# Kernel tuning notes

Measured on AMD Instinct MI355X. Metric: run time of the kernel, lower is better.

Reference implementation:

```python
"""Hybrid chunk-causal streaming-encoder trunk (Griffin-style gated parallel merge).

Each of the DEPTH layers does the following:
  h = RMSNorm(x)
  one combined input projection h @ w_in, whose columns are split into
    A: short gated conv   (B, C, xin; 512 each, 8 channel groups of 64)
    B: gMLP spatial gate  (u | v; 512 each, 4 head groups of 128 channels, 128-position blocks)
    C: diff attention     (q, k: 4 heads x 2 x 64; v: 4 heads x 128)
    D: S5 diagonal SSM    (512 channels = 32 groups of 16, 64-dim complex state per group)
    gates: 4 x D_MODEL    (one per-channel sigmoid gate per branch)
  merged = sum_b sigmoid(gate_b) * (y_b @ w_br[b]);  x = x + merged @ w_o
  x = x + SwiGLU(RMSNorm(x))
Finally RMSNorm(x).
Every mixer is chunk-causal: frame t reads only its own CHUNK-frame chunk and earlier frames.
Inputs: x (BATCH, SEQ, D_MODEL) float32; parameters stacked on a leading DEPTH axis.
Output: (BATCH, SEQ, D_MODEL).
"""
import math
import jax, jax.numpy as jnp
from jax import lax
import numpy as np

D_MODEL = 1024
BATCH = 8
SEQ = 4096
DEPTH = 2

CHUNK = 64
BRANCH_WIDTH = 512
N_BRANCH = 4
CONV_WIDTH = 3
SG_CHUNK = 128
SG_GROUPS = 4
SG_GROUP_DIM = BRANCH_WIDTH // SG_GROUPS
ATT_HEADS = 4
ATT_QK_DIM = 64
ATT_V_DIM = 2 * ATT_QK_DIM
Q_BLOCK = 128
SSM_GROUP = 16
SSM_GROUPS = BRANCH_WIDTH // SSM_GROUP
SSM_STATE = 64
FFN_HIDDEN = -(-8 * D_MODEL // (3 * 256)) * 256

QK_COLS = ATT_HEADS * 2 * ATT_QK_DIM
V_COLS = ATT_HEADS * ATT_V_DIM
SPLIT_SIZES = [BRANCH_WIDTH, BRANCH_WIDTH, BRANCH_WIDTH,
               2 * BRANCH_WIDTH,
               QK_COLS, QK_COLS, V_COLS,
               BRANCH_WIDTH,
               N_BRANCH * D_MODEL]
IN_COLS = sum(SPLIT_SIZES)
SPLIT_POINTS = [int(p) for p in np.cumsum(SPLIT_SIZES)[:-1]]


def rmsnorm(x, g, eps=1e-6):
    xf = x.astype(jnp.float32)
    y = xf * lax.rsqrt(jnp.mean(xf * xf, axis=-1, keepdims=True) + eps)
    return (y * g.astype(jnp.float32)).astype(x.dtype)


def layernorm(x, g, b, eps=1e-5):
    xf = x.astype(jnp.float32)
    mu = jnp.mean(xf, axis=-1, keepdims=True)
    var = jnp.mean(jnp.square(xf - mu), axis=-1, keepdims=True)
    y = (xf - mu) * lax.rsqrt(var + eps)
    return (y * g.astype(jnp.float32) + b.astype(jnp.float32)).astype(x.dtype)


def short_conv_mixer(b_gate, c_gate, xin, conv_w, conv_b):
    '''y = B * causal_depthwise_conv3(C * xin); all (b, s, W).'''
    z = c_gate * xin
    z = lax.conv_general_dilated(
        z, conv_w[:, None, :], window_strides=(1,), padding=[(CONV_WIDTH - 1, 0)],
        dimension_numbers=('NWC', 'WIO', 'NWC'), feature_group_count=BRANCH_WIDTH)
    return b_gate * (z + conv_b)


def spatial_gating_mixer(z, sg_w, sg_b, ln_g, ln_b):
    '''gMLP: u * (W_s norm(v) + b) with per-group lower-triangular 128x128 W_s.'''
    z = jax.nn.gelu(z)
    u, v = jnp.split(z, 2, axis=-1)
    v = layernorm(v, ln_g, ln_b)
    bsz, s, _ = v.shape
    v = v.reshape(bsz, s // SG_CHUNK, SG_CHUNK, SG_GROUPS, SG_GROUP_DIM)
    tri = jnp.tril(jnp.ones((SG_CHUNK, SG_CHUNK), dtype=bool))
    w = jnp.where(tri, sg_w, jnp.zeros_like(sg_w))
    mixed = jnp.einsum('gts,bcsgd->bctgd', w, v) + sg_b.T[:, :, None]
    return u * mixed.reshape(bsz, s, BRANCH_WIDTH)


def diff_attention_mixer(q, k, v, lam_qk, subln_g, lam_init):
    '''Differential attention, block-causal chunk mask, NoPE, swept in 128-query blocks.'''
    bsz, s, _ = q.shape
    q = q.reshape(bsz, s, ATT_HEADS, 2, ATT_QK_DIM)
    k = k.reshape(bsz, s, ATT_HEADS, 2, ATT_QK_DIM)
    v = v.reshape(bsz, s, ATT_HEADS, ATT_V_DIM)
    lf = lam_qk.astype(jnp.float32)
    lam = jnp.exp(jnp.sum(lf[0] * lf[1])) - jnp.exp(jnp.sum(lf[2] * lf[3])) + lam_init
    scale = ATT_QK_DIM ** -0.5
    n_blocks = s // Q_BLOCK
    q_blocks = q.reshape(bsz, n_blocks, Q_BLOCK, ATT_HEADS, 2, ATT_QK_DIM).transpose(1, 0, 2, 3, 4, 5)
    key_chunk = jnp.arange(s) // CHUNK

    def attend(args):
        qb, blk = args
        q_chunk = (blk * Q_BLOCK + jnp.arange(Q_BLOCK)) // CHUNK
        allowed = key_chunk[None, :] <= q_chunk[:, None]
        sc = jnp.einsum('bqhmd,bkhmd->bhmqk', qb, k).astype(jnp.float32) * scale
        sc = jnp.where(allowed, sc, -jnp.inf)
        p = jax.nn.softmax(sc, axis=-1)
        attn = p[:, :, 0] - lam * p[:, :, 1]
        return jnp.einsum('bhqk,bkhd->bqhd', attn.astype(v.dtype), v)

    o = lax.map(attend, (q_blocks, jnp.arange(n_blocks)))
    o = o.transpose(1, 0, 2, 3, 4).reshape(bsz, s, ATT_HEADS, ATT_V_DIM)
    o = rmsnorm(o, subln_g, eps=1e-5) * (1.0 - lam_init)
    return o.reshape(bsz, s, BRANCH_WIDTH)


def _linear_recurrence_combine(earlier, later):
    ar1, ai1, br1, bi1 = earlier
    ar2, ai2, br2, bi2 = later
    return (ar2 * ar1 - ai2 * ai1,
            ar2 * ai1 + ai2 * ar1,
            ar2 * br1 - ai2 * bi1 + br2,
            ar2 * bi1 + ai2 * br1 + bi2)


def s5_mixer(u, a_re, a_im, log_dt, b_re, b_im, c_re, c_im, d_skip, w_glu, b_glu):
    '''S5: per group of 16 channels a 64-dim complex diagonal state (ZOH), associative scan,
    y = Re(C state) + D u, then GELU and GLU.'''
    dtype = u.dtype
    f32 = jnp.float32
    bsz, s, _ = u.shape
    uf = u.astype(f32).reshape(bsz, s, SSM_GROUPS, SSM_GROUP)
    a_re, a_im = a_re.astype(f32), a_im.astype(f32)
    b_re, b_im = b_re.astype(f32), b_im.astype(f32)
    c_re, c_im = c_re.astype(f32), c_im.astype(f32)
    dt = jnp.exp(log_dt.astype(f32))[:, None]
    mag = jnp.exp(dt * a_re)
    ab_re = mag * jnp.cos(dt * a_im)
    ab_im = mag * jnp.sin(dt * a_im)
    den = a_re * a_re + a_im * a_im
    nr, ni = ab_re - 1.0, ab_im
    coef_re = (nr * a_re + ni * a_im) / den
    coef_im = (ni * a_re - nr * a_im) / den
    bb_re = coef_re[..., None] * b_re - coef_im[..., None] * b_im
    bb_im = coef_re[..., None] * b_im + coef_im[..., None] * b_re
    bu_re = jnp.einsum('bsgh,gph->bsgp', uf, bb_re)
    bu_im = jnp.einsum('bsgh,gph->bsgp', uf, bb_im)
    a_seq_re = jnp.broadcast_to(ab_re, bu_re.shape)
    a_seq_im = jnp.broadcast_to(ab_im, bu_re.shape)
    _, _, x_re, x_im = lax.associative_scan(
        _linear_recurrence_combine, (a_seq_re, a_seq_im, bu_re, bu_im), axis=1)
    y = jnp.einsum('bsgp,ghp->bsgh', x_re, c_re) - jnp.einsum('bsgp,ghp->bsgh', x_im, c_im)
    y = y.reshape(bsz, s, BRANCH_WIDTH) + d_skip.astype(f32) * uf.reshape(bsz, s, BRANCH_WIDTH)
    y = jax.nn.gelu(y)
    y = y * jax.nn.sigmoid(y @ w_glu.astype(f32) + b_glu.astype(f32))
    return y.astype(dtype)


def setup_inputs(seed: int = 0) -> dict:
    key = jax.random.key(seed)
    ks = jax.random.split(key, 32)
    f32 = jnp.float32
    L, D, W = DEPTH, D_MODEL, BRANCH_WIDTH
    G, P, H = SSM_GROUPS, SSM_STATE, SSM_GROUP

    def nrm(k, shape, scale):
        return jax.random.normal(k, shape, f32) * scale

    n_idx = jnp.arange(P, dtype=f32)
    return {
        'x': nrm(ks[0], (BATCH, SEQ, D), 1.0),
        'g_mix': 1.0 + nrm(ks[1], (L, D), 0.02),
        'w_in': nrm(ks[2], (L, D, IN_COLS), D ** -0.5),
        'conv_w': nrm(ks[3], (L, CONV_WIDTH, W), CONV_WIDTH ** -0.5),
        'conv_b': nrm(ks[4], (L, W), 0.02),
        'sg_w': nrm(ks[5], (L, SG_GROUPS, SG_CHUNK, SG_CHUNK), SG_CHUNK ** -0.5),
        'sg_b': 1.0 + nrm(ks[6], (L, SG_GROUPS, SG_CHUNK), 0.02),
        'sg_ln_g': 1.0 + nrm(ks[7], (L, W), 0.02),
        'sg_ln_b': nrm(ks[8], (L, W), 0.02),
        'lam_qk': nrm(ks[9], (L, 4, ATT_QK_DIM), 0.1),
        'subln_g': 1.0 + nrm(ks[10], (L, ATT_V_DIM), 0.02),
        'ssm_a_re': -0.5 + nrm(ks[11], (L, G, P), 0.01),
        'ssm_a_im': jnp.pi * n_idx + nrm(ks[12], (L, G, P), 0.01),
        'ssm_log_dt': jax.random.uniform(ks[13], (L, G), f32, math.log(1e-3), math.log(1e-1)),
        'ssm_b_re': nrm(ks[14], (L, G, P, H), (2 * H) ** -0.5),
        'ssm_b_im': nrm(ks[15], (L, G, P, H), (2 * H) ** -0.5),
        'ssm_c_re': nrm(ks[16], (L, G, H, P), P ** -0.5),
        'ssm_c_im': nrm(ks[17], (L, G, H, P), P ** -0.5),
        'ssm_d': nrm(ks[18], (L, W), 0.5),
        'w_glu': nrm(ks[19], (L, W, W), W ** -0.5),
        'b_glu': nrm(ks[20], (L, W), 0.02),
        'w_br': nrm(ks[21], (L, N_BRANCH, W, D), W ** -0.5),
        'w_o': nrm(ks[22], (L, D, D), D ** -0.5),
        'g_ffn': 1.0 + nrm(ks[23], (L, D), 0.02),
        'w_ffn_gate': nrm(ks[24], (L, D, FFN_HIDDEN), D ** -0.5),
        'w_ffn_up': nrm(ks[25], (L, D, FFN_HIDDEN), D ** -0.5),
        'w_ffn_down': nrm(ks[26], (L, FFN_HIDDEN, D), FFN_HIDDEN ** -0.5),
        'g_final': 1.0 + nrm(ks[27], (D,), 0.02),
    }


def reference(x, g_mix, w_in, conv_w, conv_b, sg_w, sg_b, sg_ln_g, sg_ln_b, lam_qk, subln_g,
              ssm_a_re, ssm_a_im, ssm_log_dt, ssm_b_re, ssm_b_im, ssm_c_re, ssm_c_im, ssm_d,
              w_glu, b_glu, w_br, w_o, g_ffn, w_ffn_gate, w_ffn_up, w_ffn_down, g_final):
    bsz, s, _ = x.shape
    for l in range(DEPTH):
        lam_init = 0.8 - 0.6 * math.exp(-0.3 * l)
        h = rmsnorm(x, g_mix[l])
        proj = h @ w_in[l]
        a_b, a_c, a_x, b_uv, c_q, c_k, c_v, d_u, gate_logits = jnp.split(proj, SPLIT_POINTS, axis=-1)

        y_a = short_conv_mixer(a_b, a_c, a_x, conv_w[l], conv_b[l])
        y_b = spatial_gating_mixer(b_uv, sg_w[l], sg_b[l], sg_ln_g[l], sg_ln_b[l])
        y_c = diff_attention_mixer(c_q, c_k, c_v, lam_qk[l], subln_g[l], lam_init)
        y_d = s5_mixer(d_u, ssm_a_re[l], ssm_a_im[l], ssm_log_dt[l], ssm_b_re[l], ssm_b_im[l],
                       ssm_c_re[l], ssm_c_im[l], ssm_d[l], w_glu[l], b_glu[l])

        gates = jax.nn.sigmoid(gate_logits).reshape(bsz, s, N_BRANCH, D_MODEL)
        branches = (y_a, y_b, y_c, y_d)
        merged = gates[:, :, 0] * (branches[0] @ w_br[l, 0])
        for n in range(1, N_BRANCH):
            merged = merged + gates[:, :, n] * (branches[n] @ w_br[l, n])
        x = x + merged @ w_o[l]

        h = rmsnorm(x, g_ffn[l])
        x = x + (jax.nn.silu(h @ w_ffn_gate[l]) * (h @ w_ffn_up[l])) @ w_ffn_down[l]
    return rmsnorm(x, g_final)
```

## Files before the change

### kernel.hip

```cpp
#include <hip/hip_runtime.h>
#include <hip/hip_cooperative_groups.h>
#include <cstdio>
#include <cstdint>
#ifndef ONE_LAUNCH
#define ONE_LAUNCH 1
#endif
namespace cg = cooperative_groups;
typedef __bf16 mk_bf16x2_t __attribute__((ext_vector_type(2)));
typedef float mk_f32x2_t __attribute__((ext_vector_type(2)));
__device__ __forceinline__ unsigned mk_pk2(float lo, float hi) { mk_f32x2_t v = {lo, hi}; mk_bf16x2_t b = __builtin_convertvector(v, mk_bf16x2_t); return __builtin_bit_cast(unsigned, b); }
__device__ __forceinline__ float mk_lo(unsigned w) { return __uint_as_float(w << 16); }
__device__ __forceinline__ float mk_hi(unsigned w) { return __uint_as_float(w & 0xffff0000u); }
__device__ __forceinline__ float mk_sigm(float x) { return __builtin_amdgcn_rcpf(1.0f + __expf(-x)); }
__device__ __forceinline__ float mk_gelu(float x) { const float u = 1.5957691216f * (x + 0.044715f * x * x * x); return x * __builtin_amdgcn_rcpf(1.0f + __expf(-u)); }
namespace pg8 {
#define PG8_LAS __attribute__((address_space(3)))
typedef unsigned short bf16_t;
typedef short bf16x8 __attribute__((ext_vector_type(8)));
typedef float f32x4 __attribute__((ext_vector_type(4)));
typedef unsigned u32x4 __attribute__((ext_vector_type(4)));
constexpr int BM = 256, BK = 64, HALF = 128, HTB = HALF * BK * 2  , STAGE_BYTES = 8 * HTB, NXCD = 8, WGM = 8;

__host__ __device__ __forceinline__ int lds_byte(int r, int c) { const int st = (r >> 4) * 2 + (c >> 5), rr = r & 15, cc = c & 31, ob = rr * 64 + cc * 2; return st * 1024 + (ob ^ (((ob >> 9) & 1) << 5)); }
__host__ __device__ __forceinline__ void stage_rc(int b, int& R, int& C) { const int st = b / 1024, sb = b % 1024, swz = sb ^ (((sb >> 9) & 1) << 5); R = (st >> 1) * 16 + swz / 64; C = (st & 1) * 32 + (swz % 64) / 2; }
__host__ __device__ __forceinline__ int perm32(int rho) { const int n = rho >> 4, i = rho & 15; return 8 * (i >> 2) + 4 * n + (i & 3); }

struct Unit { int pm, pn; };
struct Gemm { const bf16_t* A; const bf16_t* Bt; int M, N, K; };

struct StaticOrder {
    int nM, nN, nwg, G, c;
    __host__ __device__ void init(int M, int N, int G_, int c_) { nM = M / BM; nN = N / BM; nwg = nM * nN; G = G_; c = c_; }
    __host__ __device__ bool next(int i, Unit& u) const {
        const long L = (long)i * G + c; if (L >= nwg) return false;
        int wgid = (int)L; { const int q = nwg / NXCD, r = nwg % NXCD, xcd = wgid % NXCD, off = wgid / NXCD; wgid = (xcd < r ? xcd * (q + 1) : r * (q + 1) + (xcd - r) * q) + off; }
        const int nig = WGM * nN, gid = wgid / nig, fm = gid * WGM, gsz = (nM - fm) < WGM ? (nM - fm) : WGM;
        u.pm = fm + ((wgid % nig) % gsz); u.pn = (wgid % nig) / gsz; return true;
    }
    __device__ __forceinline__ void a_ready(const Unit&) const {}
    __device__ __forceinline__ void done(const Unit&) const {}
};
typedef unsigned u32x2 __attribute__((ext_vector_type(2)));
constexpr int MK_TOK = 32768;
#define MK_EPI_LOOP_AM _Pragma("unroll") for (int ai = 0; ai < 2; ++ai) _Pragma("unroll") for (int m = 0; m < 4; ++m)
__device__ __forceinline__ u32x4 pack8(const f32x4 a, const f32x4 b) { u32x4 w; w.x = mk_pk2(a[0], a[1]); w.y = mk_pk2(a[2], a[3]); w.z = mk_pk2(b[0], b[1]); w.w = mk_pk2(b[2], b[3]); return w; }
__device__ __forceinline__ void unpack8(const u32x4 w, f32x4& a, f32x4& b) { a = (f32x4){mk_lo(w.x), mk_hi(w.x), mk_lo(w.y), mk_hi(w.y)}; b = (f32x4){mk_lo(w.z), mk_hi(w.z), mk_lo(w.w), mk_hi(w.w)}; }
__device__ __forceinline__ float rstd_of(float ss) { return rsqrtf(ss * (1.0f / 1024.0f) + 1e-6f); }

struct EpiProj { static constexpr bool PERM = true, AFTER_DRAIN = false; bf16_t* P; const float* rowss;
    __device__ __forceinline__ void operator()(const f32x4 (&acc)[2][2][4][2], const Unit& u, int wr, int wc, int fr, int fq) const {
        const int row0 = u.pm * BM + wr * 64 + fr;
        bf16_t* base = P + (size_t)(u.pn >> 1) * ((size_t)MK_TOK * 512) + (u.pn & 1) * 256 + wc * 32 + 8 * fq;
        MK_EPI_LOOP_AM { const int row = row0 + ai * HALF + m * 16; const float rs = rstd_of(rowss[row]); bf16_t* rp = base + (size_t)row * 512;
#pragma unroll
            for (int bj = 0; bj < 2; ++bj) *(u32x4*)(rp + bj * HALF) = pack8(acc[ai][bj][m][0] * rs, acc[ai][bj][m][1] * rs); }
    }
};
struct EpiVT { static constexpr bool PERM = true, AFTER_DRAIN = false; bf16_t* VT; const float* rowss;
    __device__ __forceinline__ void operator()(const f32x4 (&acc)[2][2][4][2], const Unit& u, int wr, int wc, int fr, int fq) const {
        const int row0 = u.pm * BM + wr * 64 + fr, col0 = u.pn * BM + wc * 32 + 8 * fq;
        f32x4 rs[2][2];
#pragma unroll
        for (int bj = 0; bj < 2; ++bj)
#pragma unroll
            for (int n = 0; n < 2; ++n) { const f32x4 s = *(const f32x4*)(rowss + col0 + bj * HALF + 4 * n); rs[bj][n] = (f32x4){rstd_of(s[0]), rstd_of(s[1]), rstd_of(s[2]), rstd_of(s[3])}; }
        MK_EPI_LOOP_AM { const int row = row0 + ai * HALF + m * 16; bf16_t* rp = VT + (size_t)row * MK_TOK + col0;
#pragma unroll
            for (int bj = 0; bj < 2; ++bj) *(u32x4*)(rp + bj * HALF) = pack8(acc[ai][bj][m][0] * rs[bj][0], acc[ai][bj][m][1] * rs[bj][1]); }
    }
};
struct EpiGlu { static constexpr bool PERM = true, AFTER_DRAIN = false; const bf16_t* YG; bf16_t* O; const float* bias;
    __device__ __forceinline__ void operator()(const f32x4 (&acc)[2][2][4][2], const Unit& u, int wr, int wc, int fr, int fq) const {
        const int row0 = u.pm * BM + wr * 64 + fr, col0 = u.pn * BM + wc * 32 + 8 * fq;
        f32x4 bv[2][2];
#pragma unroll
        for (int bj = 0; bj < 2; ++bj)
#pragma unroll
            for (int n = 0; n < 2; ++n) bv[bj][n] = *(const f32x4*)(bias + col0 + bj * HALF + 4 * n);
        MK_EPI_LOOP_AM { const int row = row0 + ai * HALF + m * 16; const size_t off = (size_t)row * 512 + col0;
#pragma unroll
            for (int bj = 0; bj < 2; ++bj) { f32x4 y0, y1; unpack8(*(const u32x4*)(YG + off + bj * HALF), y0, y1);
                f32x4 a0 = acc[ai][bj][m][0] + bv[bj][0], a1 = acc[ai][bj][m][1] + bv[bj][1];
#pragma unroll
                for (int j = 0; j < 4; ++j) { y0[j] *= mk_sigm(a0[j]); y1[j] *= mk_sigm(a1[j]); }
                *(u32x4*)(O + off + bj * HALF) = pack8(y0, y1); } }
    }
};
struct EpiGate { static constexpr bool PERM = true, AFTER_DRAIN = false; bf16_t* GS; const float* rowss;
    __device__ __forceinline__ void operator()(const f32x4 (&acc)[2][2][4][2], const Unit& u, int wr, int wc, int fr, int fq) const {
        const int row0 = u.pm * BM + wr * 64 + fr, col0 = u.pn * BM + wc * 32 + 8 * fq;
        MK_EPI_LOOP_AM { const int row = row0 + ai * HALF + m * 16; const float rs = rstd_of(rowss[row]); const size_t off = (size_t)row * 1024 + col0;
#pragma unroll
            for (int bj = 0; bj < 2; ++bj) { f32x4 a0 = acc[ai][bj][m][0] * rs, a1 = acc[ai][bj][m][1] * rs;
#pragma unroll
                for (int j = 0; j < 4; ++j) { a0[j] = mk_sigm(a0[j]); a1[j] = mk_sigm(a1[j]); }
                *(u32x4*)(GS + off + bj * HALF) = pack8(a0, a1); } }
    }
};
template <bool FIRST> struct EpiBr { static constexpr bool PERM = true, AFTER_DRAIN = false; const bf16_t* GS; bf16_t* MG;
    __device__ __forceinline__ void operator()(const f32x4 (&acc)[2][2][4][2], const Unit& u, int wr, int wc, int fr, int fq) const {
        const int row0 = u.pm * BM + wr * 64 + fr, col0 = u.pn * BM + wc * 32 + 8 * fq;
        MK_EPI_LOOP_AM { const int row = row0 + ai * HALF + m * 16; const size_t off = (size_t)row * 1024 + col0;
#pragma unroll
            for (int bj = 0; bj < 2; ++bj) { f32x4 g0, g1; unpack8(*(const u32x4*)(GS + off + bj * HALF), g0, g1);
                f32x4 v0 = g0 * acc[ai][bj][m][0], v1 = g1 * acc[ai][bj][m][1];
                if (!FIRST) { f32x4 p0, p1; unpack8(*(const u32x4*)(MG + off + bj * HALF), p0, p1); v0 += p0; v1 += p1; }
                *(u32x4*)(MG + off + bj * HALF) = pack8(v0, v1); } }
    }
};
struct EpiResid { static constexpr bool PERM = false, AFTER_DRAIN = false; const float* xold; float* out; bf16_t* xb; float* rowss_next;
    __device__ __forceinline__ void operator()(const f32x4 (&acc)[2][2][4][2], const Unit& u, int wr, int wc, int fr, int fq) const {
        const int row0 = u.pm * BM + wr * 64 + fr, col0 = u.pn * BM + wc * 32 + 4 * fq;
        MK_EPI_LOOP_AM { const int row = row0 + ai * HALF + m * 16; const size_t off = (size_t)row * 1024 + col0; float ss = 0.f;
#pragma unroll
            for (int bj = 0; bj < 2; ++bj)
#pragma unroll
                for (int n = 0; n < 2; ++n) { const size_t o = off + bj * HALF + n * 16; const f32x4 xn = *(const f32x4*)(xold + o) + acc[ai][bj][m][n];
                    *(f32x4*)(out + o) = xn; u32x2 w; w.x = mk_pk2(xn[0], xn[1]); w.y = mk_pk2(xn[2], xn[3]); *(u32x2*)(xb + o) = w;
                    ss += (xn[0] * xn[0] + xn[1] * xn[1]) + (xn[2] * xn[2] + xn[3] * xn[3]); }
            ss += __shfl_xor(ss, 16); ss += __shfl_xor(ss, 32);
            if (fq == 0) __hip_atomic_fetch_add(rowss_next + row, ss, __ATOMIC_RELAXED, __HIP_MEMORY_SCOPE_AGENT); }
    }
};
struct EpiFfnUp { static constexpr bool PERM = true, AFTER_DRAIN = false; bf16_t* H; const float* rowss;
    __device__ __forceinline__ void operator()(const f32x4 (&acc)[2][2][4][2], const Unit& u, int wr, int wc, int fr, int fq) const {
        const int row0 = u.pm * BM + wr * 64 + fr, col0 = u.pn * HALF + wc * 32 + 8 * fq;
        MK_EPI_LOOP_AM { const int row = row0 + ai * HALF + m * 16; const float rs = rstd_of(rowss[row]);
            f32x4 g0 = acc[ai][0][m][0] * rs, g1 = acc[ai][0][m][1] * rs, u0 = acc[ai][1][m][0] * rs, u1 = acc[ai][1][m][1] * rs;
#pragma unroll
            for (int j = 0; j < 4; ++j) { g0[j] = g0[j] * mk_sigm(g0[j]) * u0[j]; g1[j] = g1[j] * mk_sigm(g1[j]) * u1[j]; }
            *(u32x4*)(H + (size_t)row * 2816 + col0) = pack8(g0, g1); }
    }
};
template <class Epi, class Sched, bool ALIGN_EPI = true, bool SP2 = true>
__device__ __forceinline__ void gemm_phase(PG8_LAS unsigned char* lds, const Gemm g, const Sched& S, const Epi& E) {
    int tid_l = threadIdx.x; asm volatile("" : "+v"(tid_l)); const int tid = tid_l, wid = __builtin_amdgcn_readfirstlane(tid >> 6), lane = tid & 63, wr = wid >> 2, wc = wid & 3, fr = lane & 15, fq = lane >> 4;
    const int K = g.K, nt = K / BK;
    unsigned voffA[2], voffB[2];
#pragma unroll
    for (int i = 0; i < 2; ++i) { int R, C; stage_rc(tid * 16 + i * 8192, R, C); const int Rb = Epi::PERM ? ((R & ~31) + perm32(R & 31)) : R;
        voffA[i] = (unsigned)(R * K + C) * 2u; voffB[i] = (unsigned)(Rb * K + C) * 2u; }
    const size_t kstep = (size_t)(BK * 2);
    const size_t hstep = (size_t)HALF * K * 2;
    const size_t tstep = 2 * hstep;
    const unsigned ldsw = (unsigned)wid * 1024u;
    const int aoff = lds_byte(wr * 64 + fr, fq * 8), boff = lds_byte(wc * 32 + fr, fq * 8);
#define PG8_SA(b, h) (((b) * 2 + (h)) * HTB)
#define PG8_SB(b, h) ((4 + (b) * 2 + (h)) * HTB)
#define PG8_STAGE(bufoff, gbase, voff) do { _Pragma("unroll") for (int _i = 0; _i < 2; ++_i) \
        __builtin_amdgcn_global_load_lds((const unsigned*)((const char*)(gbase) + (voff)[_i]), (PG8_LAS unsigned*)(lds + (bufoff) + ldsw + _i * 8192), 16, 0, 0); } while (0)
// ... 88 lines not shown
    PG8_BAR;
    if constexpr (Epi::AFTER_DRAIN) { E.fused(acc, cur, wr, wc, fr, fq, lds, wid, lane); S.done(cur); }
#undef PG8_SA
#undef PG8_SB
#undef PG8_STAGE
#undef PG8_LDA
#undef PG8_LDB
#undef PG8_MMA
#undef PG8_WAIT_V
#undef PG8_WAIT_L
#undef PG8_BAR
#undef PG8_SCHED
}
}

namespace mk {
#define LAS __attribute__((address_space(3)))
#define DI __device__ __forceinline__
typedef unsigned short bf16;
typedef pg8::bf16x8 bf16x8; typedef pg8::f32x4 f32x4; typedef pg8::u32x4 u32x4; typedef pg8::u32x2 u32x2;
typedef float f32x16 __attribute__((ext_vector_type(16)));
constexpr int TOK = 32768, DM = 1024, SEQ = 4096, BW = 512, FFH = 2816, NTHR = 512;
constexpr size_t MiB = 1024 * 1024;
constexpr size_t WS_ROWSS = 0;
constexpr size_t WS_BAR = 768 * 1024;
constexpr size_t WS_BB = 1 * MiB;
constexpr size_t WS_CM = WS_BB + 262144;
constexpr size_t WS_AP = WS_CM + 262144;
constexpr size_t WS_SGW = WS_AP + 131072;
constexpr size_t WS_E = 2 * MiB;
constexpr size_t WS_W = 10 * MiB;
constexpr size_t WL_IN = 0, WL_GLU = 17825792, WL_BR = WL_GLU + 524288, WL_O = WL_BR + 4194304, WL_FF = WL_O + 2097152, WL_D = WL_FF + 11534336, WL_SIZE = WL_D + 5767168;
static_assert(WL_SIZE == 40 * MiB, "weights per layer");
constexpr size_t WS_XB = 90 * MiB;
constexpr size_t WS_P = 154 * MiB;
constexpr size_t PBUF = 32 * MiB;
constexpr size_t WS_YG = WS_P + 9 * PBUF;
constexpr size_t WS_END = WS_YG + 32 * MiB;
constexpr int LDS_BYTES = 143360;

DI float bf2f(bf16 v) { return __uint_as_float(((unsigned)v) << 16); }
DI bf16 f2bf(float f) { return (bf16)(mk_pk2(f, 0.f) & 0xffffu); }
DI float wave_sum(float v) {
#pragma unroll
    for (int o = 1; o < 64; o <<= 1) v += __shfl_xor(v, o);
    return v; }
DI f32x16 mfma32(bf16x8 a, bf16x8 b, f32x16 c) { return __builtin_amdgcn_mfma_f32_32x32x16_bf16(a, b, c, 0, 0, 0); }
DI f32x4 mfma16(bf16x8 a, bf16x8 b, f32x4 c) { return __builtin_amdgcn_mfma_f32_16x16x32_bf16(a, b, c, 0, 0, 0); }
DI int crow(int i, int h) { return (i & 3) + 8 * (i >> 2) + 4 * h; }
DI f32x16 zero16() { f32x16 z;
#pragma unroll
    for (int i = 0; i < 16; ++i) z[i] = 0.f;
    return z; }
#define LDS_WAIT() asm volatile("s_waitcnt lgkmcnt(0)" ::: "memory")

struct Params { const float* in[28]; float* out; unsigned char* ws; int ph_lo, ph_hi; };
enum { I_X = 0, I_GMIX, I_WIN, I_CONVW, I_CONVB, I_SGW, I_SGB, I_LNG, I_LNB, I_LAMQK, I_SUBLN, I_ARE, I_AIM, I_LOGDT, I_BRE, I_BIM, I_CRE, I_CIM, I_SSMD, I_WGLU, I_BGLU, I_WBR, I_WO, I_GFFN, I_WFG, I_WFU, I_WFD, I_GFIN };

DI void tr_item(const float* W, int ldn, int k0, int n0, const float* gs, bf16* WT, int ldk, int drow0, LAS float* scr, int lane) {
    float tv[32];
#pragma unroll
// ... 23 lines not shown
    const int gw = blockIdx.x * 8 + wave, NGW = G * 8, gt = blockIdx.x * NTHR + tid, NGT = G * NTHR;
    LAS float* scr = (LAS float*)(lds + wave * 8704);
    for (int l = 0; l < 2; ++l) {
        unsigned char* wl = ws + WS_W + (size_t)l * WL_SIZE;
        for (int mi = 0; mi < 10; ++mi) {
            const float* src; int K, N; const float* gs = nullptr; bf16* dst; int map = 0;
            if (mi == 0) { src = p.in[I_WIN] + (size_t)l * 1024 * 8704; K = 1024; N = 8704; gs = p.in[I_GMIX] + l * 1024; dst = (bf16*)(wl + WL_IN); map = 1; }
            else if (mi == 1) { src = p.in[I_WGLU] + (size_t)l * 512 * 512; K = 512; N = 512; dst = (bf16*)(wl + WL_GLU); }
            else if (mi < 6) { const int b = mi - 2; src = p.in[I_WBR] + ((size_t)l * 4 + b) * 512 * 1024; K = 512; N = 1024; dst = (bf16*)(wl + WL_BR) + (size_t)b * 1024 * 512; }
            else if (mi == 6) { src = p.in[I_WO] + (size_t)l * 1024 * 1024; K = 1024; N = 1024; dst = (bf16*)(wl + WL_O); }
            else if (mi == 7) { src = p.in[I_WFG] + (size_t)l * 1024 * 2816; K = 1024; N = 2816; gs = p.in[I_GFFN] + l * 1024; dst = (bf16*)(wl + WL_FF); map = 2; }
            else if (mi == 8) { src = p.in[I_WFU] + (size_t)l * 1024 * 2816; K = 1024; N = 2816; gs = p.in[I_GFFN] + l * 1024; dst = (bf16*)(wl + WL_FF); map = 3; }
            else { src = p.in[I_WFD] + (size_t)l * 2816 * 1024; K = 2816; N = 1024; dst = (bf16*)(wl + WL_D); }
            const int nblk = N / 32, nit = (K / 64) * nblk;
            for (int it = gw; it < nit; it += NGW) {
                const int kb = it / nblk, nb = it % nblk, n0 = nb * 32; int dr = n0;
                if (map == 1) { if (n0 >= 3584 && n0 < 4096) dr = n0 + 512; else if (n0 >= 4096 && n0 < 4608) dr = n0 - 512; }
                else if (map == 2) dr = (n0 >> 7) * 256 + (n0 & 127);
                else if (map == 3) dr = (n0 >> 7) * 256 + 128 + (n0 & 127);
                tr_item(src, N, kb * 64, n0, gs, dst, K, dr, scr, lane);
            }
        }
    }
    { const float* x = p.in[I_X]; bf16* xb = (bf16*)(ws + WS_XB); float* rowss = (float*)(ws + WS_ROWSS);
        for (int row0 = gw * 4; row0 < TOK; row0 += NGW * 4) { f32x4 v[4][4];
#pragma unroll
            for (int q = 0; q < 4; ++q)
#pragma unroll
                for (int j = 0; j < 4; ++j) v[q][j] = *((const f32x4*)(x + (size_t)(row0 + q) * DM) + lane + 64 * j);
#pragma unroll
            for (int q = 0; q < 4; ++q) { float ss = 0.f;
#pragma unroll
                for (int j = 0; j < 4; ++j) { const f32x4 t = v[q][j]; ss += (t[0] * t[0] + t[1] * t[1]) + (t[2] * t[2] + t[3] * t[3]);
                    u32x2 w; w.x = mk_pk2(t[0], t[1]); w.y = mk_pk2(t[2], t[3]); *((u32x2*)(xb + (size_t)(row0 + q) * DM) + lane + 64 * j) = w; }
                ss = wave_sum(ss); if (lane == 0) rowss[row0 + q] = ss; } }
        for (int i = gt; i < 4 * TOK; i += NGT) rowss[TOK + i] = 0.f; }
    { const float* sgw = p.in[I_SGW]; bf16* o = (bf16*)(ws + WS_SGW);
        for (int i = gt; i < 2 * 4 * 128 * 128; i += NGT) { const int s = i & 127, t = (i >> 7) & 127; o[i] = f2bf(s <= t ? sgw[i] : 0.f); } }
    for (int i = gt; i < 2 * 32 * 64; i += NGT) {
        const int pp = i & 63, lg = i >> 6;
        const double dt = exp((double)p.in[I_LOGDT][lg]); const double are = p.in[I_ARE][i], aim = p.in[I_AIM][i];
        const double mag = exp(dt * are); double sn, cs; dsincos(dt * aim, sn, cs);
        const double abr = mag * cs, abi = mag * sn, den = are * are + aim * aim, nr = abr - 1.0, ni = abi;
        const double cr = (nr * are + ni * aim) / den, ci = (ni * are - nr * aim) / den;
        bf16* bb = (bf16*)(ws + WS_BB) + (size_t)lg * 128 * 16; const float* bre = p.in[I_BRE] + (size_t)i * 16; const float* bim = p.in[I_BIM] + (size_t)i * 16;
        for (int h = 0; h < 16; ++h) { const double br = bre[h], bi = bim[h]; bb[pp * 16 + h] = f2bf((float)(cr * br - ci * bi)); bb[(64 + pp) * 16 + h] = f2bf((float)(cr * bi + ci * br)); }
        bf16* cm = (bf16*)(ws + WS_CM) + (size_t)lg * 16 * 128; const float* cre = p.in[I_CRE] + (size_t)lg * 16 * 64; const float* cim = p.in[I_CIM] + (size_t)lg * 16 * 64;
        for (int h = 0; h < 16; ++h) { cm[h * 128 + pp] = f2bf(cre[h * 64 + pp]); cm[h * 128 + 64 + pp] = f2bf(-cim[h * 64 + pp]); }
        double pr = abr, pi = abi; float* ap = (float*)(ws + WS_AP) + (size_t)i * 8; ap[0] = (float)pr; ap[1] = (float)pi;
        for (int q = 0; q < 5; ++q) { const double t = pr * pr - pi * pi; pi = 2.0 * pr * pi; pr = t; }
        ap[2] = (float)pr; ap[3] = (float)pi;
        { const double t = pr * pr - pi * pi; pi = 2.0 * pr * pi; pr = t; }
        ap[4] = (float)pr; ap[5] = (float)pi; ap[6] = 0.f; ap[7] = 0.f;
    }
}

DI void phase_branchA(const Params& p, int l, int tid, int G) {
    bf16* AB = (bf16*)(p.ws + WS_P); const bf16* AC = (const bf16*)(p.ws + WS_P + PBUF); const bf16* AX = (const bf16*)(p.ws + WS_P + 2 * PBUF);
    const float* cw = p.in[I_CONVW] + l * 3 * 512; const float* cb = p.in[I_CONVB] + l * 512;
// ... 375 lines not shown
#pragma unroll
                    for (int i = 0; i < 16; ++i) { const float t = ar[s] * wr_ - ai[s] * wi_; wi_ = ar[s] * wi_ + ai[s] * wr_; wr_ = t; X[s][tt][i] += wr_; X[2 + s][tt][i] += wi_; } }
#pragma unroll
            for (int pt = 0; pt < 4; ++pt)
#pragma unroll
                for (int tt = 0; tt < 2; ++tt)
#pragma unroll
                    for (int i = 0; i < 16; ++i) *(LAS unsigned short*)(Xs + (32 * half + 16 * tt + i) * XRS + (32 * pt + r) * 2) = f2bf(X[pt][tt][i]);
#pragma unroll
            for (int ks = 0; ks < 4; ++ks) Cf[ks] = *(const bf16x8*)(CM + ((size_t)g * 16 + r16) * 128 + 32 * ks + 8 * q4);
            LDS_WAIT();
#pragma unroll
            for (int mt = 0; mt < 4; ++mt) { f32x4 acc = {0.f, 0.f, 0.f, 0.f};
#pragma unroll
                for (int ks = 0; ks < 4; ++ks) { const bf16x8 A = *(const LAS bf16x8*)(Xs + (16 * mt + r16) * XRS + (32 * ks + 8 * q4) * 2); acc = mfma16(A, Cf[ks], acc); }
                asm volatile("s_nop 15" : "+v"(acc));
#pragma unroll
                for (int j = 0; j < 4; ++j) { const size_t o = (size_t)(tok0 + 16 * mt + 4 * q4 + j) * 512 + ch; const float y = acc[j] + dk * uu[mt][j]; YG[o] = f2bf(mk_gelu(y)); } }
            LDS_WAIT();
        }
    }
}

DI void phase_final(const Params& p, int tid, int G) {
    const float* rowss = (const float*)(p.ws + WS_ROWSS) + 4 * TOK; const float* gf = p.in[I_GFIN]; float* out = p.out;
    for (size_t i = (size_t)blockIdx.x * NTHR + tid; i < (size_t)TOK * 256; i += (size_t)G * NTHR) { const int row = (int)(i >> 8), c4 = (int)(i & 255);
        const float rs = pg8::rstd_of(rowss[row]); const f32x4 v = *((const f32x4*)out + i), gv = *((const f32x4*)gf + c4); *((f32x4*)out + i) = v * rs * gv; }
}

#define XB_TMO      128
#define XB_XCNT(j)  (256  + 64 * (j))
#define XB_XSUB(j)  (1280 + 64 * (j))
#define XB_XGEN(j)  (2304 + 64 * (j))
#define XB_TOP      3328
#define XB_TOPGEN   3392
#define XCD_BAR_WORDS 3456
#define XB_SPIN_CAP (1u << 18)

__device__ __forceinline__ unsigned xb_ld(unsigned* p)              { return __hip_atomic_load(p, __ATOMIC_RELAXED, __HIP_MEMORY_SCOPE_AGENT); }
__device__ __forceinline__ unsigned xb_add(unsigned* p, unsigned v) { return __hip_atomic_fetch_add(p, v, __ATOMIC_RELAXED, __HIP_MEMORY_SCOPE_AGENT); }
__device__ __forceinline__ unsigned xb_xcc_id() { return (unsigned)__builtin_amdgcn_s_getreg((3 << 11) | 20) & 0xFu; }
#define XB_SPIN(cond, bar) do { unsigned _sp = 0; while (cond) { __builtin_amdgcn_s_sleep(1); \
    if ((++_sp & 255u) == 0u) { if (xb_ld(&(bar)[XB_TMO])) break; if (_sp > XB_SPIN_CAP) { atomicAdd(&(bar)[XB_TMO], 1u); break; } } } } while (0)

struct XcdBarrier {
    unsigned* bar; unsigned x;
    volatile LAS unsigned* st;
};

__device__ __forceinline__ XcdBarrier xcd_barrier_post(unsigned* bar, volatile LAS unsigned* st) {
// ... 48 lines not shown
__global__ void __launch_bounds__(NTHR) mega(Params p) {
    extern __shared__ __attribute__((aligned(16))) unsigned char lds_raw[];
    LAS unsigned char* lds = (LAS unsigned char*)lds_raw;
    const int G = gridDim.x;
#define LAUNDER() int tid = threadIdx.x; asm volatile("" : "+v"(tid)); const int lane = tid & 63, wave = __builtin_amdgcn_readfirstlane(tid >> 6); (void)lane; (void)wave
    const int lo = p.ph_lo, hi = p.ph_hi;
    unsigned char* ws = p.ws;
    int ph = 0;
    volatile LAS unsigned* xb_st = (volatile LAS unsigned*)(lds + 139264);
    XcdBarrier xbar; xbar.bar = (unsigned*)(ws + WS_BAR); xbar.x = 0; xbar.st = xb_st;
    if (ONE_LAUNCH) { if (threadIdx.x < 4) xb_st[threadIdx.x] = 0u; __syncthreads(); xbar = xcd_barrier_post((unsigned*)(ws + WS_BAR), xb_st); }
#ifndef ONLY_KIND
#define ONLY_KIND -1
#endif
#define KEN(k) (ONLY_KIND < 0 || ONLY_KIND == (k))
#ifndef DUP
#define DUP 0
#endif
#define REP(bit) _Pragma("unroll 1") for (int rep_ = 0; rep_ < ((DUP & (bit)) ? 2 : 1); ++rep_)
#define IN_PH() (lo <= ph && ph < hi)
#define END_PH() do { if (ONE_LAUNCH && lo <= ph && ph + 1 < hi) { if (hi < 0) cg::this_grid().sync(); else xcd_barrier(xbar); } ++ph; } while (0)
    if (IN_PH() && KEN(0)) REP(128) { LAUNDER(); phase_prep(p, lds, tid, lane, wave, G); }
    END_PH();
    bf16* XB = (bf16*)(ws + WS_XB); float* rowss = (float*)(ws + WS_ROWSS);
    for (int l = 0; l < 2; ++l) {
        unsigned char* wl = ws + WS_W + (size_t)l * WL_SIZE;
        const bf16* WinT = (const bf16*)(wl + WL_IN);
        bf16* P0 = (bf16*)(ws + WS_P);
        const float* rs_mix = rowss + (size_t)(2 * l) * TOK; float* rs_ffn = rowss + (size_t)(2 * l + 1) * TOK; float* rs_next = rowss + (size_t)(2 * l + 2) * TOK;
        pg8::StaticOrder S;
        if (IN_PH()) REP(1) {
            if (KEN(1)) { pg8::Gemm g{XB, WinT, TOK, 4096, 1024}; S.init(TOK, 4096, G, (int)blockIdx.x); pg8::EpiProj E{P0, rs_mix}; pg8::gemm_phase<pg8::EpiProj, pg8::StaticOrder>(lds, g, S, E); }
            if (KEN(2)) { pg8::Gemm g{WinT + (size_t)4096 * 1024, XB, 512, TOK, 1024}; S.init(512, TOK, G, (int)blockIdx.x); pg8::EpiVT E{(bf16*)(ws + WS_P + 8 * PBUF), rs_mix}; pg8::gemm_phase<pg8::EpiVT, pg8::StaticOrder>(lds, g, S, E); }
        }
        END_PH();
        if (IN_PH()) { if (KEN(20)) REP(4) { LAUNDER(); phase_attn2(p, l, lds, tid, lane, wave, G, (DUP & 4) && rep_ == 0 ? (bf16*)(ws + WS_YG) : (bf16*)(ws + WS_P + 5 * PBUF)); } if (KEN(21)) { LAUNDER(); phase_branchB(p, l, lds, tid, lane, wave, G); } if (KEN(22)) REP(16) { LAUNDER(); phase_ssm<false>(p, l, lds, lane, wave, G); } if (KEN(23)) { LAUNDER(); phase_branchA(p, l, tid, G); } }
        END_PH();
        if (IN_PH() && KEN(3)) REP(16) { LAUNDER(); phase_ssm<true>(p, l, lds, lane, wave, G); }
        END_PH();
        if (IN_PH() && KEN(4)) REP(64) { pg8::Gemm g{(const bf16*)(ws + WS_YG), (const bf16*)(wl + WL_GLU), TOK, 512, 512}; S.init(TOK, 512, G, (int)blockIdx.x);
            pg8::EpiGlu E{(const bf16*)(ws + WS_YG), (bf16*)(ws + WS_P + 7 * PBUF), p.in[I_BGLU] + l * 512}; pg8::gemm_phase<pg8::EpiGlu, pg8::StaticOrder>(lds, g, S, E); }
        END_PH();
        bf16* GS = (bf16*)(ws + WS_P + 1 * PBUF); bf16* MG = (bf16*)(ws + WS_P + 8 * PBUF);
        if (IN_PH() && KEN(5)) REP(8) {
#pragma unroll 1
            for (int b = 0; b < 4; ++b) {
                { pg8::Gemm g{XB, WinT + (size_t)(4608 + 1024 * b) * 1024, TOK, 1024, 1024}; S.init(TOK, 1024, G, (int)blockIdx.x); pg8::EpiGate E{GS, rs_mix}; pg8::gemm_phase<pg8::EpiGate, pg8::StaticOrder>(lds, g, S, E); }
                const size_t yb = (b == 0) ? 0 : (b == 1) ? 3 : (b == 2) ? 5 : 7;
                pg8::Gemm g{(const bf16*)(ws + WS_P + yb * PBUF), (const bf16*)(wl + WL_BR) + (size_t)b * 1024 * 512, TOK, 1024, 512}; S.init(TOK, 1024, G, (int)blockIdx.x);
                if (b == 0) { pg8::EpiBr<true> E{GS, MG}; pg8::gemm_phase<pg8::EpiBr<true>, pg8::StaticOrder>(lds, g, S, E); }
                else { pg8::EpiBr<false> E{GS, MG}; pg8::gemm_phase<pg8::EpiBr<false>, pg8::StaticOrder>(lds, g, S, E); }
            }
        }
        END_PH();
        if (IN_PH() && KEN(6)) { pg8::Gemm g{MG, (const bf16*)(wl + WL_O), TOK, 1024, 1024}; S.init(TOK, 1024, G, (int)blockIdx.x);
            pg8::EpiResid E{l == 0 ? p.in[I_X] : (const float*)p.out, p.out, XB, rs_ffn}; pg8::gemm_phase<pg8::EpiResid, pg8::StaticOrder>(lds, g, S, E); }
        END_PH();
        bf16* H = (bf16*)(ws + WS_P);
        if (IN_PH() && KEN(7)) REP(2) { pg8::Gemm g{XB, (const bf16*)(wl + WL_FF), TOK, 5632, 1024}; S.init(TOK, 5632, G, (int)blockIdx.x);
            pg8::EpiFfnUp E{H, rs_ffn}; pg8::gemm_phase<pg8::EpiFfnUp, pg8::StaticOrder>(lds, g, S, E); }
        END_PH();
        if (IN_PH() && KEN(8)) { pg8::Gemm g{H, (const bf16*)(wl + WL_D), TOK, 1024, 2816}; S.init(TOK, 1024, G, (int)blockIdx.x);
            pg8::EpiResid E{(const float*)p.out, p.out, XB, rs_next}; pg8::gemm_phase<pg8::EpiResid, pg8::StaticOrder>(lds, g, S, E); }
        END_PH();
    }
    if (IN_PH() && KEN(9)) { LAUNDER(); phase_final(p, tid, G); }
}
constexpr int N_PHASES = 18;
}

extern "C" void kernel_launch(void* const* d_in, const int* in_sizes, int n_in, void* d_out, int out_size, void* d_ws, size_t ws_size, hipStream_t stream) {
    static int grid = 0;
    if (grid == 0) {
        if (n_in != 28 || out_size != mk::TOK * mk::DM || ws_size < mk::WS_END) { fprintf(stderr, "kernel_launch: unexpected shapes (n_in %d out %d ws %zu need %zu)\n", n_in, out_size, ws_size, (size_t)mk::WS_END); grid = -1; return; }
        int dev = 0, cus = 0, per_cu = 0;
        hipGetDevice(&dev); hipDeviceGetAttribute(&cus, hipDeviceAttributeMultiprocessorCount, dev);
        if (hipFuncSetAttribute((const void*)mk::mega, hipFuncAttributeMaxDynamicSharedMemorySize, mk::LDS_BYTES) != hipSuccess) { fprintf(stderr, "kernel_launch: hipFuncSetAttribute failed\n"); grid = -1; return; }
        if (hipOccupancyMaxActiveBlocksPerMultiprocessor(&per_cu, (const void*)mk::mega, mk::NTHR, mk::LDS_BYTES) != hipSuccess || per_cu < 1) { fprintf(stderr, "kernel_launch: occupancy query says %d\n", per_cu); per_cu = 1; }
        (void)hipGetLastError();
        grid = cus * 1;
        if (grid <= 0) grid = 256;
    }
    if (grid < 0) return;
    mk::Params p{};
    for (int i = 0; i < 28; ++i) p.in[i] = (const float*)d_in[i];
    p.out = (float*)d_out; p.ws = (unsigned char*)d_ws;
// ... 12 lines not shown
```

Measured before the change: 4.448 ms.

## Use fixed-point row sums, skip final fp32 residual write, add register-only SSM pass

Row sum-of-squares accumulators become 64-bit fixed-point integers updated with integer atomics, which makes the accumulation order-independent and deterministic. The last layer's FFN residual epilogue no longer writes the fp32 output; the final RMSNorm instead reads the bf16 copy of x. This saves one fp32 write and read of the output but rounds the final activations to bf16 before normalisation. A new phase_ssm1 replaces the first SSM pass with a register-only MFMA and prefetch loop that needs no LDS.

New measurement: 4.414 ms. About the same (-0.8%).

```diff
diff --git a/kernel.hip b/kernel.hip
--- a/kernel.hip
+++ b/kernel.hip
@@ -46,24 +46,26 @@
 __device__ __forceinline__ u32x4 pack8(const f32x4 a, const f32x4 b) { u32x4 w; w.x = mk_pk2(a[0], a[1]); w.y = mk_pk2(a[2], a[3]); w.z = mk_pk2(b[0], b[1]); w.w = mk_pk2(b[2], b[3]); return w; }
 __device__ __forceinline__ void unpack8(const u32x4 w, f32x4& a, f32x4& b) { a = (f32x4){mk_lo(w.x), mk_hi(w.x), mk_lo(w.y), mk_hi(w.y)}; b = (f32x4){mk_lo(w.z), mk_hi(w.z), mk_lo(w.w), mk_hi(w.w)}; }
 __device__ __forceinline__ float rstd_of(float ss) { return rsqrtf(ss * (1.0f / 1024.0f) + 1e-6f); }
-
-struct EpiProj { static constexpr bool PERM = true, AFTER_DRAIN = false; bf16_t* P; const float* rowss;
+typedef unsigned long long rowss_t;
+__device__ __forceinline__ float rstd_row(const rowss_t* rowss, int row) { return rstd_of((float)rowss[row] * (1.0f / 4294967296.0f)); }
+
+struct EpiProj { static constexpr bool PERM = true, AFTER_DRAIN = false; bf16_t* P; const rowss_t* rowss;
     __device__ __forceinline__ void operator()(const f32x4 (&acc)[2][2][4][2], const Unit& u, int wr, int wc, int fr, int fq) const {
         const int row0 = u.pm * BM + wr * 64 + fr;
         bf16_t* base = P + (size_t)(u.pn >> 1) * ((size_t)MK_TOK * 512) + (u.pn & 1) * 256 + wc * 32 + 8 * fq;
-        MK_EPI_LOOP_AM { const int row = row0 + ai * HALF + m * 16; const float rs = rstd_of(rowss[row]); bf16_t* rp = base + (size_t)row * 512;
+        MK_EPI_LOOP_AM { const int row = row0 + ai * HALF + m * 16; const float rs = rstd_row(rowss, row); bf16_t* rp = base + (size_t)row * 512;
 #pragma unroll
             for (int bj = 0; bj < 2; ++bj) *(u32x4*)(rp + bj * HALF) = pack8(acc[ai][bj][m][0] * rs, acc[ai][bj][m][1] * rs); }
     }
 };
-struct EpiVT { static constexpr bool PERM = true, AFTER_DRAIN = false; bf16_t* VT; const float* rowss;
+struct EpiVT { static constexpr bool PERM = true, AFTER_DRAIN = false; bf16_t* VT; const rowss_t* rowss;
     __device__ __forceinline__ void operator()(const f32x4 (&acc)[2][2][4][2], const Unit& u, int wr, int wc, int fr, int fq) const {
         const int row0 = u.pm * BM + wr * 64 + fr, col0 = u.pn * BM + wc * 32 + 8 * fq;
         f32x4 rs[2][2];
 #pragma unroll
         for (int bj = 0; bj < 2; ++bj)
 #pragma unroll
-            for (int n = 0; n < 2; ++n) { const f32x4 s = *(const f32x4*)(rowss + col0 + bj * HALF + 4 * n); rs[bj][n] = (f32x4){rstd_of(s[0]), rstd_of(s[1]), rstd_of(s[2]), rstd_of(s[3])}; }
+            for (int n = 0; n < 2; ++n) { const int c_ = col0 + bj * HALF + 4 * n; rs[bj][n] = (f32x4){rstd_row(rowss, c_), rstd_row(rowss, c_ + 1), rstd_row(rowss, c_ + 2), rstd_row(rowss, c_ + 3)}; }
         MK_EPI_LOOP_AM { const int row = row0 + ai * HALF + m * 16; bf16_t* rp = VT + (size_t)row * MK_TOK + col0;
 #pragma unroll
             for (int bj = 0; bj < 2; ++bj) *(u32x4*)(rp + bj * HALF) = pack8(acc[ai][bj][m][0] * rs[bj][0], acc[ai][bj][m][1] * rs[bj][1]); }
@@ -86,10 +88,10 @@
                 *(u32x4*)(O + off + bj * HALF) = pack8(y0, y1); } }
     }
 };
-struct EpiGate { static constexpr bool PERM = true, AFTER_DRAIN = false; bf16_t* GS; const float* rowss;
+struct EpiGate { static constexpr bool PERM = true, AFTER_DRAIN = false; bf16_t* GS; const rowss_t* rowss;
     __device__ __forceinline__ void operator()(const f32x4 (&acc)[2][2][4][2], const Unit& u, int wr, int wc, int fr, int fq) const {
         const int row0 = u.pm * BM + wr * 64 + fr, col0 = u.pn * BM + wc * 32 + 8 * fq;
-        MK_EPI_LOOP_AM { const int row = row0 + ai * HALF + m * 16; const float rs = rstd_of(rowss[row]); const size_t off = (size_t)row * 1024 + col0;
+        MK_EPI_LOOP_AM { const int row = row0 + ai * HALF + m * 16; const float rs = rstd_row(rowss, row); const size_t off = (size_t)row * 1024 + col0;
 #pragma unroll
             for (int bj = 0; bj < 2; ++bj) { f32x4 a0 = acc[ai][bj][m][0] * rs, a1 = acc[ai][bj][m][1] * rs;
 #pragma unroll
@@ -108,7 +110,7 @@
                 *(u32x4*)(MG + off + bj * HALF) = pack8(v0, v1); } }
     }
 };
-struct EpiResid { static constexpr bool PERM = false, AFTER_DRAIN = false; const float* xold; float* out; bf16_t* xb; float* rowss_next;
+struct EpiResid { static constexpr bool PERM = false, AFTER_DRAIN = false; const float* xold; float* out; bf16_t* xb; rowss_t* rowss_next; int write_out;
     __device__ __forceinline__ void operator()(const f32x4 (&acc)[2][2][4][2], const Unit& u, int wr, int wc, int fr, int fq) const {
         const int row0 = u.pm * BM + wr * 64 + fr, col0 = u.pn * BM + wc * 32 + 4 * fq;
         MK_EPI_LOOP_AM { const int row = row0 + ai * HALF + m * 16; const size_t off = (size_t)row * 1024 + col0; float ss = 0.f;
@@ -116,16 +118,16 @@
             for (int bj = 0; bj < 2; ++bj)
 #pragma unroll
                 for (int n = 0; n < 2; ++n) { const size_t o = off + bj * HALF + n * 16; const f32x4 xn = *(const f32x4*)(xold + o) + acc[ai][bj][m][n];
-                    *(f32x4*)(out + o) = xn; u32x2 w; w.x = mk_pk2(xn[0], xn[1]); w.y = mk_pk2(xn[2], xn[3]); *(u32x2*)(xb + o) = w;
+                    if (write_out) *(f32x4*)(out + o) = xn; u32x2 w; w.x = mk_pk2(xn[0], xn[1]); w.y = mk_pk2(xn[2], xn[3]); *(u32x2*)(xb + o) = w;
                     ss += (xn[0] * xn[0] + xn[1] * xn[1]) + (xn[2] * xn[2] + xn[3] * xn[3]); }
             ss += __shfl_xor(ss, 16); ss += __shfl_xor(ss, 32);
-            if (fq == 0) __hip_atomic_fetch_add(rowss_next + row, ss, __ATOMIC_RELAXED, __HIP_MEMORY_SCOPE_AGENT); }
+            if (fq == 0) __hip_atomic_fetch_add(rowss_next + row, (rowss_t)(ss * 4294967296.0f), __ATOMIC_RELAXED, __HIP_MEMORY_SCOPE_AGENT); }
     }
 };
-struct EpiFfnUp { static constexpr bool PERM = true, AFTER_DRAIN = false; bf16_t* H; const float* rowss;
+struct EpiFfnUp { static constexpr bool PERM = true, AFTER_DRAIN = false; bf16_t* H; const rowss_t* rowss;
     __device__ __forceinline__ void operator()(const f32x4 (&acc)[2][2][4][2], const Unit& u, int wr, int wc, int fr, int fq) const {
         const int row0 = u.pm * BM + wr * 64 + fr, col0 = u.pn * HALF + wc * 32 + 8 * fq;
-        MK_EPI_LOOP_AM { const int row = row0 + ai * HALF + m * 16; const float rs = rstd_of(rowss[row]);
+        MK_EPI_LOOP_AM { const int row = row0 + ai * HALF + m * 16; const float rs = rstd_row(rowss, row);
             f32x4 g0 = acc[ai][0][m][0] * rs, g1 = acc[ai][0][m][1] * rs, u0 = acc[ai][1][m][0] * rs, u1 = acc[ai][1][m][1] * rs;
 #pragma unroll
             for (int j = 0; j < 4; ++j) { g0[j] = g0[j] * mk_sigm(g0[j]) * u0[j]; g1[j] = g1[j] * mk_sigm(g1[j]) * u1[j]; }
@@ -260,7 +262,7 @@
 typedef float f32x16 __attribute__((ext_vector_type(16)));
 constexpr int TOK = 32768, DM = 1024, SEQ = 4096, BW = 512, FFH = 2816, NTHR = 512;
 constexpr size_t MiB = 1024 * 1024;
-constexpr size_t WS_ROWSS = 0;
+constexpr size_t WS_ROWSS = 474 * MiB;
 constexpr size_t WS_BAR = 768 * 1024;
 constexpr size_t WS_BB = 1 * MiB;
 constexpr size_t WS_CM = WS_BB + 262144;
@@ -274,7 +276,7 @@
 constexpr size_t WS_P = 154 * MiB;
 constexpr size_t PBUF = 32 * MiB;
 constexpr size_t WS_YG = WS_P + 9 * PBUF;
-constexpr size_t WS_END = WS_YG + 32 * MiB;
+constexpr size_t WS_END = WS_YG + 32 * MiB + 2 * MiB;
 constexpr int LDS_BYTES = 143360;
 
 DI float bf2f(bf16 v) { return __uint_as_float(((unsigned)v) << 16); }
@@ -344,7 +346,7 @@
             }
         }
     }
-    { const float* x = p.in[I_X]; bf16* xb = (bf16*)(ws + WS_XB); float* rowss = (float*)(ws + WS_ROWSS);
+    { const float* x = p.in[I_X]; bf16* xb = (bf16*)(ws + WS_XB); pg8::rowss_t* rowss = (pg8::rowss_t*)(ws + WS_ROWSS);
         for (int row0 = gw * 4; row0 < TOK; row0 += NGW * 4) { f32x4 v[4][4];
 #pragma unroll
             for (int q = 0; q < 4; ++q)
@@ -355,8 +357,8 @@
 #pragma unroll
                 for (int j = 0; j < 4; ++j) { const f32x4 t = v[q][j]; ss += (t[0] * t[0] + t[1] * t[1]) + (t[2] * t[2] + t[3] * t[3]);
                     u32x2 w; w.x = mk_pk2(t[0], t[1]); w.y = mk_pk2(t[2], t[3]); *((u32x2*)(xb + (size_t)(row0 + q) * DM) + lane + 64 * j) = w; }
-                ss = wave_sum(ss); if (lane == 0) rowss[row0 + q] = ss; } }
-        for (int i = gt; i < 4 * TOK; i += NGT) rowss[TOK + i] = 0.f; }
+                ss = wave_sum(ss); if (lane == 0) rowss[row0 + q] = (pg8::rowss_t)(ss * 4294967296.0f); } }
+        for (int i = gt; i < 4 * TOK; i += NGT) rowss[TOK + i] = 0ull; }
     { const float* sgw = p.in[I_SGW]; bf16* o = (bf16*)(ws + WS_SGW);
         for (int i = gt; i < 2 * 4 * 128 * 128; i += NGT) { const int s = i & 127, t = (i >> 7) & 127; o[i] = f2bf(s <= t ? sgw[i] : 0.f); } }
     for (int i = gt; i < 2 * 32 * 64; i += NGT) {
@@ -778,10 +780,50 @@
     }
 }
 
+DI void phase_ssm1(const Params& p, int l, int lane, int wave, int G) {
+    const bf16* DU = (const bf16*)(p.ws + WS_P + 7 * PBUF); float* E = (float*)(p.ws + WS_E);
+    const bf16* BB = (const bf16*)(p.ws + WS_BB) + (size_t)l * 32 * 128 * 16;
+    const float* AP = (const float*)(p.ws + WS_AP) + (size_t)l * 32 * 64 * 8;
+    const int r = lane & 31, half = lane >> 5;
+    const int tau0 = 32 * ((r >> 2) & 1) + (r & 3) + 4 * (r >> 3);
+    const int step = G * 8; int it = blockIdx.x * 8 + wave;
+    bf16x8 Uf[2], Bf[4]; f32x4 apv[2];
+#define SSM1_LOAD(IT) do { const int c_ = (IT) & 63, g_ = ((IT) >> 6) & 31, b_ = (IT) >> 11; const size_t t0_ = (size_t)(b_ * SEQ + c_ * 64 + tau0) * 512 + g_ * 16 + 8 * half; \
+        Uf[0] = *(const bf16x8*)(DU + t0_); Uf[1] = *(const bf16x8*)(DU + t0_ + (size_t)16 * 512); \
+        _Pragma("unroll") for (int pt = 0; pt < 4; ++pt) Bf[pt] = *(const bf16x8*)(BB + ((size_t)g_ * 128 + 32 * pt + r) * 16 + 8 * half); \
+        _Pragma("unroll") for (int s = 0; s < 2; ++s) apv[s] = *(const f32x4*)(AP + ((size_t)g_ * 64 + 32 * s + r) * 8); } while (0)
+    if (it < 16384) SSM1_LOAD(it);
+    for (; it < 16384; it += step) {
+        const int c = it & 63, g = (it >> 6) & 31, b = it >> 11;
+        f32x16 X[4][2];
+#pragma unroll
+        for (int pt = 0; pt < 4; ++pt)
+#pragma unroll
+            for (int tt = 0; tt < 2; ++tt) X[pt][tt] = mfma32(Uf[tt], Bf[pt], zero16());
+        float ar[2], ai[2], a32r[2], a32i[2];
+#pragma unroll
+        for (int s = 0; s < 2; ++s) { ar[s] = apv[s][0]; ai[s] = apv[s][1]; a32r[s] = apv[s][2]; a32i[s] = apv[s][3]; }
+        asm volatile("s_nop 15\n\ts_nop 15" : "+v"(X[0][0]), "+v"(X[0][1]), "+v"(X[1][0]), "+v"(X[1][1]), "+v"(X[2][0]), "+v"(X[2][1]), "+v"(X[3][0]), "+v"(X[3][1]));
+        if (it + step < 16384) SSM1_LOAD(it + step);
+#pragma unroll
+        for (int s = 0; s < 2; ++s) { float xr = 0.f, xi = 0.f;
+#pragma unroll
+            for (int tt = 0; tt < 2; ++tt)
+#pragma unroll
+                for (int k = 0; k < 16; ++k) { const float nr = ar[s] * xr - ai[s] * xi + X[s][tt][k], ni = ar[s] * xi + ai[s] * xr + X[2 + s][tt][k]; xr = nr; xi = ni; }
+            const float oxr = __shfl_xor(xr, 32), oxi = __shfl_xor(xi, 32);
+            if (half == 1) { float2 e; e.x = xr + a32r[s] * oxr - a32i[s] * oxi; e.y = xi + a32r[s] * oxi + a32i[s] * oxr;
+                *(float2*)(E + (((size_t)(b * 32 + g) * 64 + c) * 64 + 32 * s + r) * 2) = e; } }
+    }
+#undef SSM1_LOAD
+}
+
 DI void phase_final(const Params& p, int tid, int G) {
-    const float* rowss = (const float*)(p.ws + WS_ROWSS) + 4 * TOK; const float* gf = p.in[I_GFIN]; float* out = p.out;
-    for (size_t i = (size_t)blockIdx.x * NTHR + tid; i < (size_t)TOK * 256; i += (size_t)G * NTHR) { const int row = (int)(i >> 8), c4 = (int)(i & 255);
-        const float rs = pg8::rstd_of(rowss[row]); const f32x4 v = *((const f32x4*)out + i), gv = *((const f32x4*)gf + c4); *((f32x4*)out + i) = v * rs * gv; }
+    const pg8::rowss_t* rowss = (const pg8::rowss_t*)(p.ws + WS_ROWSS) + (size_t)4 * TOK; const float* gf = p.in[I_GFIN]; float* out = p.out; const bf16* xb = (const bf16*)(p.ws + WS_XB);
+    for (size_t i = (size_t)blockIdx.x * NTHR + tid; i < (size_t)TOK * 128; i += (size_t)G * NTHR) { const int row = (int)(i >> 7), c8 = (int)(i & 127);
+        const float rs = pg8::rstd_row(rowss, row); f32x4 v0, v1; pg8::unpack8(*((const u32x4*)xb + i), v0, v1);
+        const f32x4 g0 = *((const f32x4*)gf + 2 * c8), g1 = *((const f32x4*)gf + 2 * c8 + 1);
+        *((f32x4*)out + 2 * i) = v0 * rs * g0; *((f32x4*)out + 2 * i + 1) = v1 * rs * g1; }
 }
 
 #define XB_TMO      128
@@ -876,19 +918,19 @@
 #define END_PH() do { if (ONE_LAUNCH && lo <= ph && ph + 1 < hi) { if (hi < 0) cg::this_grid().sync(); else xcd_barrier(xbar); } ++ph; } while (0)
     if (IN_PH() && KEN(0)) REP(128) { LAUNDER(); phase_prep(p, lds, tid, lane, wave, G); }
     END_PH();
-    bf16* XB = (bf16*)(ws + WS_XB); float* rowss = (float*)(ws + WS_ROWSS);
+    bf16* XB = (bf16*)(ws + WS_XB); pg8::rowss_t* rowss = (pg8::rowss_t*)(ws + WS_ROWSS);
     for (int l = 0; l < 2; ++l) {
         unsigned char* wl = ws + WS_W + (size_t)l * WL_SIZE;
         const bf16* WinT = (const bf16*)(wl + WL_IN);
         bf16* P0 = (bf16*)(ws + WS_P);
-        const float* rs_mix = rowss + (size_t)(2 * l) * TOK; float* rs_ffn = rowss + (size_t)(2 * l + 1) * TOK; float* rs_next = rowss + (size_t)(2 * l + 2) * TOK;
+        const pg8::rowss_t* rs_mix = rowss + (size_t)(2 * l) * TOK; pg8::rowss_t* rs_ffn = rowss + (size_t)(2 * l + 1) * TOK; pg8::rowss_t* rs_next = rowss + (size_t)(2 * l + 2) * TOK;
         pg8::StaticOrder S;
         if (IN_PH()) REP(1) {
             if (KEN(1)) { pg8::Gemm g{XB, WinT, TOK, 4096, 1024}; S.init(TOK, 4096, G, (int)blockIdx.x); pg8::EpiProj E{P0, rs_mix}; pg8::gemm_phase<pg8::EpiProj, pg8::StaticOrder>(lds, g, S, E); }
             if (KEN(2)) { pg8::Gemm g{WinT + (size_t)4096 * 1024, XB, 512, TOK, 1024}; S.init(512, TOK, G, (int)blockIdx.x); pg8::EpiVT E{(bf16*)(ws + WS_P + 8 * PBUF), rs_mix}; pg8::gemm_phase<pg8::EpiVT, pg8::StaticOrder>(lds, g, S, E); }
         }
         END_PH();
-        if (IN_PH()) { if (KEN(20)) REP(4) { LAUNDER(); phase_attn2(p, l, lds, tid, lane, wave, G, (DUP & 4) && rep_ == 0 ? (bf16*)(ws + WS_YG) : (bf16*)(ws + WS_P + 5 * PBUF)); } if (KEN(21)) { LAUNDER(); phase_branchB(p, l, lds, tid, lane, wave, G); } if (KEN(22)) REP(16) { LAUNDER(); phase_ssm<false>(p, l, lds, lane, wave, G); } if (KEN(23)) { LAUNDER(); phase_branchA(p, l, tid, G); } }
+        if (IN_PH()) { if (KEN(20)) REP(4) { LAUNDER(); phase_attn2(p, l, lds, tid, lane, wave, G, (DUP & 4) && rep_ == 0 ? (bf16*)(ws + WS_YG) : (bf16*)(ws + WS_P + 5 * PBUF)); } if (KEN(21)) { LAUNDER(); phase_branchB(p, l, lds, tid, lane, wave, G); } if (KEN(22)) REP(16) { LAUNDER(); phase_ssm1(p, l, lane, wave, G); } if (KEN(23)) { LAUNDER(); phase_branchA(p, l, tid, G); } }
         END_PH();
         if (IN_PH() && KEN(3)) REP(16) { LAUNDER(); phase_ssm<true>(p, l, lds, lane, wave, G); }
         END_PH();
@@ -908,14 +950,14 @@
         }
         END_PH();
         if (IN_PH() && KEN(6)) { pg8::Gemm g{MG, (const bf16*)(wl + WL_O), TOK, 1024, 1024}; S.init(TOK, 1024, G, (int)blockIdx.x);
-            pg8::EpiResid E{l == 0 ? p.in[I_X] : (const float*)p.out, p.out, XB, rs_ffn}; pg8::gemm_phase<pg8::EpiResid, pg8::StaticOrder>(lds, g, S, E); }
+            pg8::EpiResid E{l == 0 ? p.in[I_X] : (const float*)p.out, p.out, XB, rs_ffn, 1}; pg8::gemm_phase<pg8::EpiResid, pg8::StaticOrder>(lds, g, S, E); }
         END_PH();
         bf16* H = (bf16*)(ws + WS_P);
         if (IN_PH() && KEN(7)) REP(2) { pg8::Gemm g{XB, (const bf16*)(wl + WL_FF), TOK, 5632, 1024}; S.init(TOK, 5632, G, (int)blockIdx.x);
             pg8::EpiFfnUp E{H, rs_ffn}; pg8::gemm_phase<pg8::EpiFfnUp, pg8::StaticOrder>(lds, g, S, E); }
         END_PH();
         if (IN_PH() && KEN(8)) { pg8::Gemm g{H, (const bf16*)(wl + WL_D), TOK, 1024, 2816}; S.init(TOK, 1024, G, (int)blockIdx.x);
-            pg8::EpiResid E{(const float*)p.out, p.out, XB, rs_next}; pg8::gemm_phase<pg8::EpiResid, pg8::StaticOrder>(lds, g, S, E); }
+            pg8::EpiResid E{(const float*)p.out, p.out, XB, rs_next, l == 0 ? 1 : 0}; pg8::gemm_phase<pg8::EpiResid, pg8::StaticOrder>(lds, g, S, E); }
         END_PH();
     }
     if (IN_PH() && KEN(9)) { LAUNDER(); phase_final(p, tid, G); }
```
